# Optimization experiments

Hardware: AMD Instinct MI355X
Metric: run time of the kernel (lower is better)

## Reference

```python
import math, functools
import jax, jax.numpy as jnp
from jax import lax

D_MODEL = 1024
BATCH = 16
SEQ = 2048
DEPTH = 2
DEC_BATCH = 16
DEC_SEQ = 16
PAST_LEN = 2048

CHUNK = 64
HEAD_DIM = 64
N_MIXERS = 2
A_HEADS = 16
A_LEFT_CHUNKS = 8
A_REL_CLIP = 128
B_Q_HEADS = 16
B_KV_HEADS = 4
B_WINDOW = 128
B_LEFT_CHUNKS = B_WINDOW // CHUNK
D_FF = 2816
ROPE_THETA = 10000.0
LN_EPS = 1e-5
DEEPNORM_ALPHA = (2.0 * DEPTH) ** 0.25
DEEPNORM_BETA = (8.0 * DEPTH) ** -0.25
N_A_LAYERS = (DEPTH + 1) // 2
N_B_LAYERS = DEPTH // 2


def _layer_norm(x, g, b):
    xf = x.astype(jnp.float32)
    mu = jnp.mean(xf, axis=-1, keepdims=True)
    var = jnp.mean(jnp.square(xf - mu), axis=-1, keepdims=True)
    y = (xf - mu) * lax.rsqrt(var + LN_EPS) * g.astype(jnp.float32) + b.astype(jnp.float32)
    return y.astype(x.dtype)


def _post_norm(x, sub, g, b):
    return _layer_norm(DEEPNORM_ALPHA * x + sub, g, b)


def _swiglu(x, w_in, w_down):
    gate, up = jnp.split(x @ w_in, 2, axis=-1)
    return (jax.nn.silu(gate) * up) @ w_down


def _rope(x, pos):
    half = HEAD_DIM // 2
    inv = ROPE_THETA ** (-jnp.arange(half, dtype=jnp.float32) / half)
    ang = pos.astype(jnp.float32)[:, None] * inv[None, :]
    cos = jnp.cos(ang)[None, :, None, :]
    sin = jnp.sin(ang)[None, :, None, :]
    xf = x.astype(jnp.float32)
    x1, x2 = xf[..., :half], xf[..., half:]
    return jnp.concatenate([x1 * cos - x2 * sin, x2 * cos + x1 * sin], axis=-1).astype(x.dtype)


def _split_qkv(h, hq, hkv):
    bsz, t, _ = h.shape
    q, k, v = jnp.split(h, [hq * HEAD_DIM, (hq + hkv) * HEAD_DIM], axis=-1)
    return (q.reshape(bsz, t, hq, HEAD_DIM), k.reshape(bsz, t, hkv, HEAD_DIM),
            v.reshape(bsz, t, hkv, HEAD_DIM))


def _rel_bias(table, q_off, k_off):
    rel = jnp.clip(q_off[:, None] - k_off[None, :], -A_REL_CLIP, A_REL_CLIP) + A_REL_CLIP
    return table.astype(jnp.float32)[:, rel][:, None]


def _attend(q, k, v, valid, bias, sinks):
    s = jnp.einsum("bqhgd,bkhd->bhgqk", q, k, preferred_element_type=jnp.float32) * (HEAD_DIM ** -0.5)
    if bias is not None:
        s = s + bias
    if valid is not None:
        s = jnp.where(valid, s, -jnp.inf)
    if sinks is None:
        p = jax.nn.softmax(s, axis=-1)
    else:
        sk = sinks.astype(jnp.float32)[None, :, :, None, None]
        m = jnp.maximum(jnp.max(s, axis=-1, keepdims=True), sk)
        e = jnp.exp(s - m)
        p = e / (jnp.sum(e, axis=-1, keepdims=True) + jnp.exp(sk - m))
    return jnp.einsum("bhgqk,bkhd->bqhgd", p.astype(v.dtype), v)


def _band_attention(q, k, v, n_left, bias, sinks):
    bsz, s_len, hkv, g, hd = q.shape
    n_chunks = s_len // CHUNK
    pad = n_left * CHUNK
    band = pad + CHUNK
    kp = jnp.pad(k, ((0, 0), (pad, 0), (0, 0), (0, 0)))
    vp = jnp.pad(v, ((0, 0), (pad, 0), (0, 0), (0, 0)))
    qc = jnp.moveaxis(q.reshape(bsz, n_chunks, CHUNK, hkv, g, hd), 1, 0)
    offs = jnp.arange(band) - pad

    def one_chunk(args):
        c, qb = args
        start = c * CHUNK
        kb = lax.dynamic_slice_in_dim(kp, start, band, axis=1)
        vb = lax.dynamic_slice_in_dim(vp, start, band, axis=1)
        valid = (start + offs >= 0)[None, :]
        return _attend(qb, kb, vb, valid, bias, sinks)

    out = lax.map(one_chunk, (jnp.arange(n_chunks), qc))
    return jnp.moveaxis(out, 0, 1).reshape(bsz, s_len, hkv * g * hd)


def _mixer_a_prompt(x, w_qkv, w_o, table):
    bsz, s_len, _ = x.shape
    q, k, v = _split_qkv(x @ w_qkv, A_HEADS, A_HEADS)
    pad = A_LEFT_CHUNKS * CHUNK
    bias = _rel_bias(table, jnp.arange(CHUNK), jnp.arange(pad + CHUNK) - pad)
    o = _band_attention(q.reshape(bsz, s_len, A_HEADS, 1, HEAD_DIM), k, v, A_LEFT_CHUNKS, bias, None)
    keep = min(pad, s_len)
    return o @ w_o, k[:, s_len - keep:], v[:, s_len - keep:]


def _mixer_a_step(x, w_qkv, w_o, table, k_cache, v_cache):
    bsz, t, _ = x.shape
    q, k, v = _split_qkv(x @ w_qkv, A_HEADS, A_HEADS)
    lc = k_cache.shape[1]
    kk = jnp.concatenate([k_cache, k], axis=1)
    vv = jnp.concatenate([v_cache, v], axis=1)
    bias = _rel_bias(table, jnp.arange(t), jnp.arange(lc + t) - lc)
    o = _attend(q.reshape(bsz, t, A_HEADS, 1, HEAD_DIM), kk, vv, None, bias, None)
    return o.reshape(bsz, t, A_HEADS * HEAD_DIM) @ w_o, k, v


def _mixer_b_prompt(x, w_qkv, w_o, sinks):
    bsz, s_len, _ = x.shape
    q, k, v = _split_qkv(x @ w_qkv, B_Q_HEADS, B_KV_HEADS)
    pos = jnp.arange(s_len)
    q, k = _rope(q, pos), _rope(k, pos)
    g = B_Q_HEADS // B_KV_HEADS
    o = _band_attention(q.reshape(bsz, s_len, B_KV_HEADS, g, HEAD_DIM), k, v, B_LEFT_CHUNKS,
                        None, sinks.reshape(B_KV_HEADS, g))
    keep = min(B_WINDOW, s_len)
    return o @ w_o, k[:, s_len - keep:], v[:, s_len - keep:]


def _mixer_b_step(x, w_qkv, w_o, sinks, k_cache, v_cache):
    bsz, t, _ = x.shape
    q, k, v = _split_qkv(x @ w_qkv, B_Q_HEADS, B_KV_HEADS)
    pos = PAST_LEN + jnp.arange(t)
    q, k = _rope(q, pos), _rope(k, pos)
    g = B_Q_HEADS // B_KV_HEADS
    kk = jnp.concatenate([k_cache, k], axis=1)
    vv = jnp.concatenate([v_cache, v], axis=1)
    o = _attend(q.reshape(bsz, t, B_KV_HEADS, g, HEAD_DIM), kk, vv, None, None,
                sinks.reshape(B_KV_HEADS, g))
    return o.reshape(bsz, t, B_Q_HEADS * HEAD_DIM) @ w_o, k, v


def _macaron_layer(x, i, mixer, ln_g, ln_b, w_ffn_in, w_ffn_down):
    x = _post_norm(x, 0.5 * _swiglu(x, w_ffn_in[i, 0], w_ffn_down[i, 0]), ln_g[i, 0], ln_b[i, 0])
    m, k_new, v_new = mixer(x)
    x = _post_norm(x, m, ln_g[i, 1], ln_b[i, 1])
    x = _post_norm(x, 0.5 * _swiglu(x, w_ffn_in[i, 1], w_ffn_down[i, 1]), ln_g[i, 2], ln_b[i, 2])
    return x, k_new, v_new


def setup_inputs(seed: int = 0) -> dict:
    key = jax.random.key(seed)
    ks = jax.random.split(key, 16)
    f32 = jnp.float32

    def nrm(k, shape, scale):
        return scale * jax.random.normal(k, shape, f32)

    la = min(A_LEFT_CHUNKS * CHUNK, PAST_LEN)
    lb = min(B_WINDOW, PAST_LEN)
    qkv_b_cols = (B_Q_HEADS + 2 * B_KV_HEADS) * HEAD_DIM
    return {
        "x_prompt": nrm(ks[0], (BATCH, SEQ, D_MODEL), 1.0),
        "x_sample": nrm(ks[1], (DEC_BATCH, DEC_SEQ, D_MODEL), 1.0),
        "cache_a_k": nrm(ks[2], (N_A_LAYERS, DEC_BATCH, la, A_HEADS, HEAD_DIM), 1.0),
        "cache_a_v": nrm(ks[3], (N_A_LAYERS, DEC_BATCH, la, A_HEADS, HEAD_DIM), 1.0),
        "cache_b_k": nrm(ks[4], (N_B_LAYERS, DEC_BATCH, lb, B_KV_HEADS, HEAD_DIM), 1.0),
        "cache_b_v": nrm(ks[5], (N_B_LAYERS, DEC_BATCH, lb, B_KV_HEADS, HEAD_DIM), 1.0),
        "ln_g": 1.0 + nrm(ks[6], (DEPTH, 3, D_MODEL), 0.02),
        "ln_b": nrm(ks[7], (DEPTH, 3, D_MODEL), 0.02),
        "w_ffn_in": nrm(ks[8], (DEPTH, 2, D_MODEL, 2 * D_FF), D_MODEL ** -0.5),
        "w_ffn_down": nrm(ks[9], (DEPTH, 2, D_FF, D_MODEL), DEEPNORM_BETA * D_FF ** -0.5),
        "w_qkv_a": nrm(ks[10], (N_A_LAYERS, D_MODEL, 3 * A_HEADS * HEAD_DIM), D_MODEL ** -0.5),
        "w_o_a": nrm(ks[11], (N_A_LAYERS, A_HEADS * HEAD_DIM, D_MODEL),
                     DEEPNORM_BETA * (A_HEADS * HEAD_DIM) ** -0.5),
        "rel_bias_a": nrm(ks[12], (N_A_LAYERS, A_HEADS, 2 * A_REL_CLIP + 1), 0.5),
        "w_qkv_b": nrm(ks[13], (N_B_LAYERS, D_MODEL, qkv_b_cols), D_MODEL ** -0.5),
        "w_o_b": nrm(ks[14], (N_B_LAYERS, B_Q_HEADS * HEAD_DIM, D_MODEL),
                     DEEPNORM_BETA * (B_Q_HEADS * HEAD_DIM) ** -0.5),
        "sinks_b": nrm(ks[15], (N_B_LAYERS, B_Q_HEADS), 1.0),
    }


def reference(x_prompt, x_sample, cache_a_k, cache_a_v, cache_b_k, cache_b_v,
              ln_g, ln_b, w_ffn_in, w_ffn_down, w_qkv_a, w_o_a, rel_bias_a,
              w_qkv_b, w_o_b, sinks_b):
    xp, xs = x_prompt, x_sample
    ak_p, av_p, bk_p, bv_p = [], [], [], []
    ak_s, av_s, bk_s, bv_s = [], [], [], []
    for i in range(DEPTH):
        j = i // N_MIXERS
        if i % N_MIXERS == 0:
            mix_p = functools.partial(_mixer_a_prompt, w_qkv=w_qkv_a[j], w_o=w_o_a[j], table=rel_bias_a[j])
            mix_s = functools.partial(_mixer_a_step, w_qkv=w_qkv_a[j], w_o=w_o_a[j], table=rel_bias_a[j],
                                      k_cache=cache_a_k[j], v_cache=cache_a_v[j])
        else:
            mix_p = functools.partial(_mixer_b_prompt, w_qkv=w_qkv_b[j], w_o=w_o_b[j], sinks=sinks_b[j])
            mix_s = functools.partial(_mixer_b_step, w_qkv=w_qkv_b[j], w_o=w_o_b[j], sinks=sinks_b[j],
                                      k_cache=cache_b_k[j], v_cache=cache_b_v[j])
        xp, kp_new, vp_new = _macaron_layer(xp, i, mix_p, ln_g, ln_b, w_ffn_in, w_ffn_down)
        xs, ks_new, vs_new = _macaron_layer(xs, i, mix_s, ln_g, ln_b, w_ffn_in, w_ffn_down)
        if i % N_MIXERS == 0:
            ak_p.append(kp_new); av_p.append(vp_new); ak_s.append(ks_new); av_s.append(vs_new)
        else:
            bk_p.append(kp_new); bv_p.append(vp_new); bk_s.append(ks_new); bv_s.append(vs_new)
    return (xp, xs,
            jnp.stack(ak_p), jnp.stack(av_p), jnp.stack(bk_p), jnp.stack(bv_p),
            jnp.stack(ak_s), jnp.stack(av_s), jnp.stack(bk_s), jnp.stack(bv_s))
```

## Files before the change

### kernel.hip

```cpp
#include <hip/hip_runtime.h>
#include <hip/hip_cooperative_groups.h>
#include <cstdio>
#include <cstdint>
namespace cg = cooperative_groups;
namespace pg8 {
#define PG8_LAS __attribute__((address_space(3)))
typedef unsigned short bf16_t;
typedef short bf16x8 __attribute__((ext_vector_type(8)));
typedef float f32x4 __attribute__((ext_vector_type(4)));
typedef unsigned u32x4 __attribute__((ext_vector_type(4)));
constexpr int BM = 256, BK = 64, HALF = 128, HTB = HALF * BK * 2  , STAGE_BYTES = 8 * HTB, NXCD = 8, WGM = 8;

__host__ __device__ __forceinline__ int lds_byte(int r, int c) { const int st = (r >> 4) * 2 + (c >> 5), rr = r & 15, cc = c & 31, ob = rr * 64 + cc * 2; return st * 1024 + (ob ^ (((ob >> 9) & 1) << 5)); }
__host__ __device__ __forceinline__ void stage_rc(int b, int& R, int& C) { const int st = b / 1024, sb = b % 1024, swz = sb ^ (((sb >> 9) & 1) << 5); R = (st >> 1) * 16 + swz / 64; C = (st & 1) * 32 + (swz % 64) / 2; }
__host__ __device__ __forceinline__ int perm32(int rho) { const int n = rho >> 4, i = rho & 15; return 8 * (i >> 2) + 4 * n + (i & 3); }

struct Unit { int pm, pn; };
struct Gemm { const bf16_t* A; const bf16_t* Bt; int M, N, K; };

struct StaticOrder {
    int nM, nN, nwg, G, c;
    __host__ __device__ void init(int M, int N, int G_, int c_) { nM = M / BM; nN = N / BM; nwg = nM * nN; G = G_; c = c_; }
    __host__ __device__ bool next(int i, Unit& u) const {
        const long L = (long)i * G + c; if (L >= nwg) return false;
// ... 241 lines not shown
    __device__ __forceinline__ void row_op(const Ctx& cx, int pm, int pn, int wc, int row, int fq, const f32x4 (&v)[2][2]) const {
        const int col0 = pn * 256 + wc * 32 + 4 * fq;
        const bool first = (cx.stp == nullptr);
        float mean = 0.f, rstd = 1.f;
        if (!first) row_mean_rstd(cx.stp, row, fq, mean, rstd);
        const float* src = first ? (pm < 128 ? cx.xp + (unsigned)row * DM : cx.xs + (unsigned)(row - MP) * DM) : cx.Z + (unsigned)row * DM;
        float s = 0.f, q = 0.f;
#pragma unroll
        for (int bj = 0; bj < 2; ++bj)
#pragma unroll
            for (int n = 0; n < 2; ++n) {
                const int col = col0 + bj * 128 + n * 16;
                f32x4 x = *(const f32x4*)(src + col);
                if (!first) { const f32x4 gv = *(const f32x4*)(cx.g + col), bv = *(const f32x4*)(cx.b + col); x = (x - mean) * rstd * gv + bv; }
                const f32x4 zn = ALPHA * x + cs * v[bj][n];
                *(f32x4*)(cx.Z + (unsigned)row * DM + col) = zn;
                *(u32x2*)(cx.Zb + (unsigned)row * DM + col) = pk4(zn);
                s += (zn[0] + zn[1]) + (zn[2] + zn[3]);
                q += (zn[0] * zn[0] + zn[1] * zn[1]) + (zn[2] * zn[2] + zn[3] * zn[3]);
            }
        s += __shfl_xor(s, 16); s += __shfl_xor(s, 32); q += __shfl_xor(q, 16); q += __shfl_xor(q, 32);
        if (fq == 0) *(f32x2v*)(cx.stn + (unsigned)row * 32 + (pn * 4 + wc) * 2) = (f32x2v){s, q};
    }
    PG8_EPI_WALK()
};

struct EpiQkvA {
    static constexpr bool PERM = false, AFTER_DRAIN = false;
    int cnt;
    struct Ctx { const float* st; const float* c1; const float* c2; bf16_t* Q; bf16_t* Kp; bf16_t* Vtp; bf16_t* Ks; bf16_t* Vts; float* outp; };
    __device__ __forceinline__ Ctx ctx() const {
        unsigned char* wsp = get_args()->ws; Ctx c; c.outp = get_args()->out;
        c.st = (const float*)(wsp + ((cnt & 1) ? WS_STA : WS_STB)); c.c1 = (const float*)(wsp + WS_MISC) + MC_QKVA; c.c2 = c.c1 + 3072;
        c.Q = (bf16_t*)(wsp + WS_BIG); c.Kp = (bf16_t*)(wsp + WS_BIG + BIG_K); c.Vtp = (bf16_t*)(wsp + WS_BIG + BIG_VT); c.Ks = (bf16_t*)(wsp + WS_KSA); c.Vts = (bf16_t*)(wsp + WS_VTSA); return c; }
    __device__ __forceinline__ void row_op(const Ctx& cx, int pm, int pn, int wc, int row, int fq, const f32x4 (&va)[2][2]) const {
        const int typ = pn >> 2, hc0 = (pn & 3) * 256 + wc * 32 + 4 * fq, ns0 = pn * 256 + wc * 32 + 4 * fq;
        const bool sample = (pm == 128);
        float* okp = cx.outp + OUT_AKP; float* ovp = cx.outp + OUT_AVP; float* oks = cx.outp + OUT_AKS; float* ovs = cx.outp + OUT_AVS;
        float mean, rstd; row_mean_rstd(cx.st, row, fq, mean, rstd);
        int b, pos; if (!sample) { b = row >> 11; pos = row & 2047; } else { const int r = row - MP; b = r >> 4; pos = r & 15; }
#pragma unroll
        for (int bj = 0; bj < 2; ++bj)
#pragma unroll
            for (int n = 0; n < 2; ++n) {
                const int hc = hc0 + bj * 128 + n * 16;
                const f32x4 v = (va[bj][n] - mean * *(const f32x4*)(cx.c1 + ns0 + bj * 128 + n * 16)) * rstd + *(const f32x4*)(cx.c2 + ns0 + bj * 128 + n * 16);
                if (typ == 0) { *(u32x2*)(cx.Q + (unsigned)row * DM + hc) = pk4(v); }
                else if (typ == 1) {
                    if (!sample) { *(u32x2*)(cx.Kp + (unsigned)row * DM + hc) = pk4(v); if (pos >= 1536) *(f32x4*)(okp + ((unsigned)(b * 512 + pos - 1536) * DM + hc)) = v; }
                    else { *(u32x2*)(cx.Ks + ((unsigned)(b * 544 + 512 + pos) * DM + hc)) = pk4(v); *(f32x4*)(oks + ((unsigned)(b * 16 + pos) * DM + hc)) = v; }
                } else {
                    const int h = hc >> 6, d = hc & 63;
                    if (!sample) {
                        bf16_t* vt = cx.Vtp + ((unsigned)((b * 16 + h) * 64 + d) * 2048 + pos);
#pragma unroll
                        for (int j = 0; j < 4; ++j) vt[(unsigned)j * 2048] = (bf16_t)f2bf(v[j]);
                        if (pos >= 1536) *(f32x4*)(ovp + ((unsigned)(b * 512 + pos - 1536) * DM + hc)) = v;
                    } else {
                        bf16_t* vt = cx.Vts + ((unsigned)((b * 16 + h) * 64 + d) * 544 + 512 + pos);
#pragma unroll
                        for (int j = 0; j < 4; ++j) vt[(unsigned)j * 544] = (bf16_t)f2bf(v[j]);
                        *(f32x4*)(ovs + ((unsigned)(b * 16 + pos) * DM + hc)) = v;
                    }
                }
            }
    }
    PG8_EPI_WALK()
};

struct EpiQkvB {
    static constexpr bool PERM = false, AFTER_DRAIN = false;
    int cnt;
    struct Ctx { const float* st; const float* c1; const float* c2; const float* rope; bf16_t* Q; bf16_t* Kp; bf16_t* Vtp; bf16_t* Ks; bf16_t* Vts; float* outp; };
    __device__ __forceinline__ Ctx ctx() const {
        unsigned char* wsp = get_args()->ws; Ctx c; c.outp = get_args()->out;
        c.st = (const float*)(wsp + ((cnt & 1) ? WS_STA : WS_STB)); c.c1 = (const float*)(wsp + WS_MISC) + MC_QKVB; c.c2 = c.c1 + 1536; c.rope = (const float*)(wsp + WS_MISC) + MC_ROPE;
        c.Q = (bf16_t*)(wsp + WS_BIG); c.Kp = (bf16_t*)(wsp + WS_BIG + BIG_K); c.Vtp = (bf16_t*)(wsp + WS_BIG + BIG_VT); c.Ks = (bf16_t*)(wsp + WS_KSB); c.Vts = (bf16_t*)(wsp + WS_VTSB); return c; }
    __device__ __forceinline__ void row_op(const Ctx& cx, int pm, int pn, int wc, int row, int fq, const f32x4 (&va)[2][2]) const {
        const int ns0 = pn * 256 + wc * 32 + 4 * fq;
        const bool sample = (pm == 128);
        float* okp = cx.outp + OUT_BKP; float* ovp = cx.outp + OUT_BVP; float* oks = cx.outp + OUT_BKS; float* ovs = cx.outp + OUT_BVS;
        const int dlo = 16 * (wc & 1) + 4 * fq;
        float mean, rstd; row_mean_rstd(cx.st, row, fq, mean, rstd);
        int b, pos; if (!sample) { b = row >> 11; pos = row & 2047; } else { const int r = row - MP; b = r >> 4; pos = r & 15; }
        if (pn < 5) {
            const int rp = sample ? 2048 + pos : pos;
            const f32x4 cs0 = *(const f32x4*)(cx.rope + ((unsigned)rp * 32 + dlo) * 2), cs1 = *(const f32x4*)(cx.rope + ((unsigned)rp * 32 + dlo) * 2 + 4);
            const f32x4 cc = (f32x4){cs0[0], cs0[2], cs1[0], cs1[2]}, ss = (f32x4){cs0[1], cs0[3], cs1[1], cs1[3]};
#pragma unroll
            for (int bj = 0; bj < 2; ++bj) {
                const f32x4 x1 = (va[bj][0] - mean * *(const f32x4*)(cx.c1 + ns0 + bj * 128)) * rstd + *(const f32x4*)(cx.c2 + ns0 + bj * 128);
                const f32x4 x2 = (va[bj][1] - mean * *(const f32x4*)(cx.c1 + ns0 + bj * 128 + 16)) * rstd + *(const f32x4*)(cx.c2 + ns0 + bj * 128 + 16);
                const f32x4 lo = x1 * cc - x2 * ss, hi = x2 * cc + x1 * ss;
                const int hit = bj * 2 + (wc >> 1);
                if (pn < 4) {
                    const int hc = (pn * 4 + hit) * 64 + dlo;
                    *(u32x2*)(cx.Q + (unsigned)row * DM + hc) = pk4(lo); *(u32x2*)(cx.Q + (unsigned)row * DM + hc + 32) = pk4(hi);
                } else {
                    const int kc = hit * 64 + dlo;
                    if (!sample) {
                        *(u32x2*)(cx.Kp + (unsigned)row * 256 + kc) = pk4(lo); *(u32x2*)(cx.Kp + (unsigned)row * 256 + kc + 32) = pk4(hi);
                        if (pos >= 1920) { float* o = okp + ((unsigned)(b * 128 + pos - 1920) * 256 + kc); *(f32x4*)o = lo; *(f32x4*)(o + 32) = hi; }
                    } else {
                        bf16_t* kd = cx.Ks + ((unsigned)(b * 160 + 128 + pos) * 256 + kc); *(u32x2*)kd = pk4(lo); *(u32x2*)(kd + 32) = pk4(hi);
                        float* o = oks + ((unsigned)(b * 16 + pos) * 256 + kc); *(f32x4*)o = lo; *(f32x4*)(o + 32) = hi;
                    }
                }
            }
        } else {
#pragma unroll
            for (int bj = 0; bj < 2; ++bj)
#pragma unroll
                for (int n = 0; n < 2; ++n) {
                    const int hc = bj * 128 + wc * 32 + n * 16 + 4 * fq, kvh = hc >> 6, d = hc & 63;
                    const f32x4 v = (va[bj][n] - mean * *(const f32x4*)(cx.c1 + ns0 + bj * 128 + n * 16)) * rstd + *(const f32x4*)(cx.c2 + ns0 + bj * 128 + n * 16);
                    if (!sample) {
                        bf16_t* vt = cx.Vtp + ((unsigned)((b * 4 + kvh) * 64 + d) * 2048 + pos);
#pragma unroll
                        for (int j = 0; j < 4; ++j) vt[(unsigned)j * 2048] = (bf16_t)f2bf(v[j]);
                        if (pos >= 1920) *(f32x4*)(ovp + ((unsigned)(b * 128 + pos - 1920) * 256 + hc)) = v;
                    } else {
                        bf16_t* vt = cx.Vts + ((unsigned)((b * 4 + kvh) * 64 + d) * 160 + 128 + pos);
#pragma unroll
                        for (int j = 0; j < 4; ++j) vt[(unsigned)j * 160] = (bf16_t)f2bf(v[j]);
                        *(f32x4*)(ovs + ((unsigned)(b * 16 + pos) * 256 + hc)) = v;
                    }
                }
        }
    }
    PG8_EPI_WALK()
};

template <class Epi>
__device__ __forceinline__ void small_gemm(PG8_LAS unsigned char* lds, const bf16_t* A, const bf16_t* Bt, int N, int K, const Epi& E) {
    typedef float f32x16 __attribute__((ext_vector_type(16)));
    int tid_o = threadIdx.x; asm volatile("" : "+v"(tid_o));
    const int tid = tid_o, wid = __builtin_amdgcn_readfirstlane(tid >> 6), lane = tid & 63, r = lane & 31, h = lane >> 5;
    const int ntiles = 8 * (N / 64), ks = K / 8;
    PG8_LAS float* part = (PG8_LAS float*)lds;
    const typename Epi::Ctx cx = E.ctx();
    for (int tile = blockIdx.x; tile < ntiles; tile += gridDim.x) {
        const int tm = tile & 7, tn = tile >> 3, pn = tn >> 2, wc = tn & 3;
        const bf16_t* ap = A + (size_t)(MP + tm * 32 + r) * K + wid * ks + 8 * h;
        const bf16_t* bp0 = Bt + (size_t)(pn * 256 + wc * 32 + r) * K + wid * ks + 8 * h;
        const bf16_t* bp1 = bp0 + (size_t)128 * K;
        f32x16 acc0, acc1;
#pragma unroll
        for (int i = 0; i < 16; ++i) { acc0[i] = 0.f; acc1[i] = 0.f; }
#pragma unroll 2
        for (int k0 = 0; k0 < ks; k0 += 16) {
            const bf16x8 a = *(const bf16x8*)(ap + k0), b0 = *(const bf16x8*)(bp0 + k0), b1 = *(const bf16x8*)(bp1 + k0);
            acc0 = __builtin_amdgcn_mfma_f32_32x32x16_bf16(b0, a, acc0, 0, 0, 0);
            acc1 = __builtin_amdgcn_mfma_f32_32x32x16_bf16(b1, a, acc1, 0, 0, 0);
        }
#pragma unroll
        for (int g = 0; g < 4; ++g) {
            *(PG8_LAS f32x4*)(part + ((wid * 2 + 0) * 32 + r) * 36 + 8 * g + 4 * h) = (f32x4){acc0[4 * g], acc0[4 * g + 1], acc0[4 * g + 2], acc0[4 * g + 3]};
            *(PG8_LAS f32x4*)(part + ((wid * 2 + 1) * 32 + r) * 36 + 8 * g + 4 * h) = (f32x4){acc1[4 * g], acc1[4 * g + 1], acc1[4 * g + 2], acc1[4 * g + 3]};
        }
        __syncthreads();
        if (wid < 2) {
            const int fr = lane & 15, fq = lane >> 4, rr = wid * 16 + fr;
            f32x4 v[2][2];
#pragma unroll
            for (int bj = 0; bj < 2; ++bj)
#pragma unroll
                for (int n = 0; n < 2; ++n) {
                    f32x4 s = *(const PG8_LAS f32x4*)(part + ((0 * 2 + bj) * 32 + rr) * 36 + 16 * n + 4 * fq);
#pragma unroll
                    for (int w = 1; w < 8; ++w) s += *(const PG8_LAS f32x4*)(part + ((w * 2 + bj) * 32 + rr) * 36 + 16 * n + 4 * fq);
                    v[bj][n] = s;
                }
            E.row_op(cx, 128, pn, wc, MP + tm * 32 + rr, fq, v);
        }
        __syncthreads();
    }
}
}
template <bool MODE_A>
__device__ __forceinline__ void attn_wave(const bf16_t* Qrow0, int ldq, int nq, const bf16_t* Kb, int ldk, const bf16_t* Vt, int ldv,
                                          int kt0, int kt1, int nvalid, int qpos0, const float* tabg, LAS float* tab, float sink, bf16_t* Orow0, int ldo, int lane) {
    const int r = lane & 31, h = lane >> 5;
    const int qr = r < nq ? r : nq - 1;
    if (MODE_A) {
#pragma unroll
        for (int i = 0; i < 5; ++i) { const int idx = lane + 64 * i; if (idx < 257) tab[idx] = tabg[idx] * LOG2E; }
        asm volatile("s_waitcnt vmcnt(0) lgkmcnt(0)" ::: "memory");
    }
    bf16x8 qf[4];
#pragma unroll
    for (int s = 0; s < 4; ++s) qf[s] = *(const bf16x8*)(Qrow0 + (size_t)qr * ldq + 16 * s + 8 * h);
    const int pr = (r & ~12) | ((r & 4) << 1) | ((r & 8) >> 1);
    f32x16 O0, O1;
#pragma unroll
    for (int i = 0; i < 16; ++i) { O0[i] = 0.f; O1[i] = 0.f; }
    float mrun = MODE_A ? -1e30f : sink * LOG2E;
    float l = MODE_A ? 0.f : (h == 0 ? 1.f : 0.f);
    const float SC = 0.125f * LOG2E;
    const float tconst = MODE_A ? tab[256] : 0.f;
    const bf16_t* kbase = Kb + (size_t)pr * ldk + 8 * h;
    const bf16_t* vbase = Vt + (size_t)r * ldv + 8 * h;
#define ATT_LOAD(kt_, kf_, vf_) do { const int k0_ = (kt_) * 32; const bf16_t* kp_ = kbase + (size_t)k0_ * ldk; \
        _Pragma("unroll") for (int s = 0; s < 4; ++s) kf_[s] = *(const bf16x8*)(kp_ + 16 * s); \
        _Pragma("unroll") for (int dt = 0; dt < 2; ++dt) _Pragma("unroll") for (int s = 0; s < 2; ++s) vf_[dt][s] = *(const bf16x8*)(vbase + (size_t)(dt * 32) * ldv + k0_ + 16 * s); } while (0)
#define ATT_COMPUTE(kt_, kf_, vf_) do { const int k0 = (kt_) * 32; \
        f32x16 S; _Pragma("unroll") for (int i = 0; i < 16; ++i) S[i] = 0.f; \
        _Pragma("unroll") for (int s = 0; s < 4; ++s) S = __builtin_amdgcn_mfma_f32_32x32x16_bf16(kf_[s], qf[s], S, 0, 0, 0); \
        float t[16]; const int qp = qpos0 + r; \
        const bool farblk = MODE_A && (qpos0 - (k0 + 31) >= 128); \
        float mx = -1e30f; \
        _Pragma("unroll") for (int i = 0; i < 16; ++i) { \
            const int key = k0 + 16 * (i >> 3) + 8 * h + (i & 7); float bias = 0.f; \
            if (MODE_A) { if (farblk) bias = tconst; else { int rel = qp - key; rel = rel < -128 ? -128 : (rel > 128 ? 128 : rel); bias = tab[rel + 128]; } } \
            float v = S[i] * SC + bias; if (key >= nvalid) v = -1e30f; t[i] = v; mx = fmaxf(mx, v); } \
        mx = fmaxf(mx, __shfl_xor(mx, 32)); \
        const float mnew = fmaxf(mrun, mx); const float alpha = __builtin_amdgcn_exp2f(mrun - mnew); mrun = mnew; \
        float ps = 0.f; \
        _Pragma("unroll") for (int i = 0; i < 16; ++i) { t[i] = __builtin_amdgcn_exp2f(t[i] - mnew); ps += t[i]; } \
        l = l * alpha + ps; \
        _Pragma("unroll") for (int i = 0; i < 16; ++i) { O0[i] *= alpha; O1[i] *= alpha; } \
        bf16x8 pf[2]; \
        _Pragma("unroll") for (int s = 0; s < 2; ++s) { u32x4 w; w.x = pg8::cvt_pk_bf16(t[8 * s + 0], t[8 * s + 1]); w.y = pg8::cvt_pk_bf16(t[8 * s + 2], t[8 * s + 3]); \
            w.z = pg8::cvt_pk_bf16(t[8 * s + 4], t[8 * s + 5]); w.w = pg8::cvt_pk_bf16(t[8 * s + 6], t[8 * s + 7]); pf[s] = __builtin_bit_cast(bf16x8, w); } \
        O0 = __builtin_amdgcn_mfma_f32_32x32x16_bf16(vf_[0][0], pf[0], O0, 0, 0, 0); O0 = __builtin_amdgcn_mfma_f32_32x32x16_bf16(vf_[0][1], pf[1], O0, 0, 0, 0); \
        O1 = __builtin_amdgcn_mfma_f32_32x32x16_bf16(vf_[1][0], pf[0], O1, 0, 0, 0); O1 = __builtin_amdgcn_mfma_f32_32x32x16_bf16(vf_[1][1], pf[1], O1, 0, 0, 0); } while (0)
    bf16x8 kfa[4], vfa[2][2], kfb[4], vfb[2][2];
    ATT_LOAD(kt0, kfa, vfa);
    for (int kt = kt0; kt < kt1; kt += 2) {
        const int kn1 = kt + 1 < kt1 ? kt + 1 : kt;
        ATT_LOAD(kn1, kfb, vfb);
        ATT_COMPUTE(kt, kfa, vfa);
        if (kt + 1 < kt1) {
            const int kn2 = kt + 2 < kt1 ? kt + 2 : kt + 1;
            ATT_LOAD(kn2, kfa, vfa);
            ATT_COMPUTE(kt + 1, kfb, vfb);
        }
    }
#undef ATT_LOAD
#undef ATT_COMPUTE
    l += __shfl_xor(l, 32);
    const float inv = 1.0f / l;
    if (r < nq) {
        bf16_t* op = Orow0 + (size_t)r * ldo + 4 * h;
#pragma unroll
        for (int g = 0; g < 4; ++g) {
            f32x4 a = (f32x4){O0[4 * g], O0[4 * g + 1], O0[4 * g + 2], O0[4 * g + 3]} * inv;
            f32x4 b = (f32x4){O1[4 * g], O1[4 * g + 1], O1[4 * g + 2], O1[4 * g + 3]} * inv;
            *(u32x2*)(op + 8 * g) = pk4(a);
            *(u32x2*)(op + 32 + 8 * g) = pk4(b);
        }
    }
}

__device__ __forceinline__ void prep_weight_item(const float* W, int K, int N, int cb0, int cb1, const float* g, const float* b, bf16_t* Bt, int row0, float* c1, float* c2,
                                                 LAS float* scr, int lane, int kbeg, int kend) {
    const int c = lane & 31, col = c < 16 ? cb0 + c : cb1 + c - 16;
    float a1 = 0.f, a2 = 0.f;
    for (int k0 = kbeg; k0 < kend; k0 += 64) {
#pragma unroll 8
        for (int i = 0; i < 32; ++i) {
            const int kk = 2 * i + (lane >> 5);
            const float w = W[(size_t)(k0 + kk) * N + col];
            float v = w;
            if (g) { v = w * g[k0 + kk]; a2 += w * b[k0 + kk]; }
            v = bfround(v); a1 += v;
            scr[kk * 33 + c] = v;
        }
        asm volatile("s_waitcnt lgkmcnt(0)" ::: "memory");
        const int c8 = lane & 7;
#pragma unroll
        for (int j = 0; j < 4; ++j) {
            const int n = (lane >> 3) + 8 * j; const LAS float* s = scr + (8 * c8) * 33 + n;
            u32x4 o;
            o.x = (__builtin_bit_cast(unsigned, s[0 * 33]) >> 16) | (__builtin_bit_cast(unsigned, s[1 * 33]) & 0xffff0000u);
            o.y = (__builtin_bit_cast(unsigned, s[2 * 33]) >> 16) | (__builtin_bit_cast(unsigned, s[3 * 33]) & 0xffff0000u);
            o.z = (__builtin_bit_cast(unsigned, s[4 * 33]) >> 16) | (__builtin_bit_cast(unsigned, s[5 * 33]) & 0xffff0000u);
            o.w = (__builtin_bit_cast(unsigned, s[6 * 33]) >> 16) | (__builtin_bit_cast(unsigned, s[7 * 33]) & 0xffff0000u);
            *(u32x4*)(Bt + (size_t)(row0 + n) * K + k0 + 8 * c8) = o;
        }
        asm volatile("s_waitcnt lgkmcnt(0)" ::: "memory");
    }
    a1 += __shfl_xor(a1, 32); a2 += __shfl_xor(a2, 32);
    if (c1 && lane < 32) { atomicAdd(c1 + row0 + c, a1); atomicAdd(c2 + row0 + c, a2); }
}
constexpr int N_PHASES = 16;
#include <cstdint>
#include <cstdlib>
#include <vector>

#include <cstdint>
#include <cstdlib>
#include <vector>

#define XB_TMO      128
#define XB_XCNT(j)  (256  + 64 * (j))
#define XB_XSUB(j)  (1280 + 64 * (j))
#define XB_XGEN(j)  (2304 + 64 * (j))
#define XB_TOP      3328
#define XB_TOPGEN   3392
#define XCD_BAR_WORDS 3456
#define XB_SPIN_CAP (1u << 18)

__device__ __forceinline__ unsigned xb_ld(unsigned* p)              { return __hip_atomic_load(p, __ATOMIC_RELAXED, __HIP_MEMORY_SCOPE_AGENT); }
__device__ __forceinline__ unsigned xb_add(unsigned* p, unsigned v) { return __hip_atomic_fetch_add(p, v, __ATOMIC_RELAXED, __HIP_MEMORY_SCOPE_AGENT); }
// ... 173 lines not shown
                for (int e = 0; e < 8; ++e) v[e] = cav[((size_t)(b * 512 + p8 * 8 + e) * 16 + h) * 64 + d];
                o.x = pk2(v[0], v[1]); o.y = pk2(v[2], v[3]); o.z = pk2(v[4], v[5]); o.w = pk2(v[6], v[7]); }
            if (p8 < 64 || p8 >= 66) *(u32x4*)(Vtsa + ((size_t)((b * 16 + h) * 64 + d) * 544 + p8 * 8)) = o;
        }
        for (long i = gt; i < 16L * 160 * 32; i += NGT) {
            const int c8 = (int)(i & 31); const int bp = (int)(i >> 5); const int b = bp / 160, pos = bp % 160;
            u32x4 o = (u32x4){0u, 0u, 0u, 0u};
            if (pos < 128) { const float* src = cbk + ((size_t)(b * 128 + pos) * 256 + c8 * 8); const f32x4 a = *(const f32x4*)src, c = *(const f32x4*)(src + 4);
                o.x = pk2(a[0], a[1]); o.y = pk2(a[2], a[3]); o.z = pk2(c[0], c[1]); o.w = pk2(c[2], c[3]); }
            if (pos < 128 || pos >= 144) *(u32x4*)(Ksb + (size_t)bp * 256 + c8 * 8) = o;
        }
        for (long i = gt; i < 16L * 4 * 20 * 64; i += NGT) {
            const int d = (int)(i & 63); long t = i >> 6; const int p8 = (int)(t % 20); t /= 20; const int h = (int)(t & 3), b = (int)(t >> 2);
            u32x4 o = (u32x4){0u, 0u, 0u, 0u};
            if (p8 < 16) { float v[8];
#pragma unroll
                for (int e = 0; e < 8; ++e) v[e] = cbv[((size_t)(b * 128 + p8 * 8 + e) * 4 + h) * 64 + d];
                o.x = pk2(v[0], v[1]); o.y = pk2(v[2], v[3]); o.z = pk2(v[4], v[5]); o.w = pk2(v[6], v[7]); }
            if (p8 < 16 || p8 >= 18) *(u32x4*)(Vtsb + ((size_t)((b * 4 + h) * 64 + d) * 160 + p8 * 8)) = o;
        }
    }
    SEAM(0);

#pragma unroll 1
    for (int s = 0; s < 14; ++s) {
        if (IN(s + 1)) {
            const int L = s / 7, k = s % 7;
            const int c = 3 * L + (k > 1) + (k > 4);
            if (false) {}
#ifndef NO_SW
            else if (k == 0 || k == 5)
#pragma unroll 1
            for (int rep = 0; rep < ((PROBE_DUP & 2) ? 2 : 1); ++rep) {
                const int w = 2 * L + (k == 5);
                pg8::Gemm g{Zb, Win + (size_t)w * 2 * FF * DM, MP, 2 * FF, DM}; pg8::StaticOrder S; S.init(MP, 2 * FF, G, bid);
                pg8::EpiSwiglu E{w, c};
                pg8::small_gemm<pg8::EpiSwiglu>(lds, g.A, g.Bt, g.N, g.K, E);
                pg8::gemm_phase<pg8::EpiSwiglu, pg8::StaticOrder, true, true>(lds, g, S, E);
            }
#endif
#ifndef NO_RES
            else if (k == 1 || k == 6 || k == 4) {
                const bool wo = (k == 4);
                const bf16_t* Bt = wo ? (L == 0 ? Woa : Wob) : Wdn + (size_t)(2 * L + (k == 6)) * DM * FF;
                pg8::Gemm g{wo ? Qb : Hb, Bt, MP, DM, wo ? DM : FF}; pg8::StaticOrder S; S.init(MP, DM, G, bid);
                pg8::EpiResid E{c, wo ? 1.0f : 0.5f};
                pg8::small_gemm<pg8::EpiResid>(lds, g.A, g.Bt, g.N, g.K, E);
                pg8::gemm_phase<pg8::EpiResid, pg8::StaticOrder, true, true>(lds, g, S, E);
            }
#endif
#ifndef NO_QKV
            else if (k == 2)
#pragma unroll 1
            for (int rep = 0; rep < ((PROBE_DUP & 8) ? 2 : 1); ++rep) {
                if (L == 0) {
                    pg8::Gemm g{Zb, Wqkva, MP, 3072, DM}; pg8::StaticOrder S; S.init(MP, 3072, G, bid);
                    pg8::EpiQkvA E{c};
                    pg8::small_gemm<pg8::EpiQkvA>(lds, g.A, g.Bt, g.N, g.K, E);
                    pg8::gemm_phase<pg8::EpiQkvA, pg8::StaticOrder, true, true>(lds, g, S, E);
                } else {
                    pg8::Gemm g{Zb, Wqkvb, MP, 1536, DM}; pg8::StaticOrder S; S.init(MP, 1536, G, bid);
                    pg8::EpiQkvB E{c};
                    pg8::small_gemm<pg8::EpiQkvB>(lds, g.A, g.Bt, g.N, g.K, E);
                    pg8::gemm_phase<pg8::EpiQkvB, pg8::StaticOrder, true, true>(lds, g, S, E);
                }
            }
#endif
#ifndef NO_ATT
            else
#pragma unroll 1
            for (int rep = 0; rep < ((PROBE_DUP & 4) ? 2 : 1); ++rep) {
                bf16_t* Ob = ((PROBE_DUP & 4) && rep == 0) ? (bf16_t*)(WSP + 400 * MiB) : Qb;
                int lane_o = threadIdx.x & 63; asm volatile("" : "+v"(lane_o)); const int lane = lane_o;
                for (int bu = bid; bu < 2048 + 32; bu += G) {
                    if (L == 0) {
                        if (bu < 2048) { const int b = bu >> 7, h = (bu >> 3) & 15, chunk = (bu & 7) * 4 + (wave >> 1), half = wave & 1;
                            const size_t row0 = (size_t)b * 2048 + chunk * 64 + half * 32;
                            attn_wave<true>(Qb + row0 * DM + h * 64, DM, 32, Kpb + (size_t)b * 2048 * DM + h * 64, DM, Vtpb + (size_t)((b * 16 + h) * 64) * 2048, 2048,
                                            (chunk > 8 ? chunk - 8 : 0) * 2, (chunk + 1) * 2, 1 << 30, chunk * 64 + half * 32, relb + h * 257, (LAS float*)(lds + wave * 2048), 0.f, Ob + row0 * DM + h * 64, DM, lane);
                        } else { const int wu = (bu - 2048) * 8 + wave, b = wu >> 4, h = wu & 15; const size_t row0 = (size_t)MP + b * 16;
                            attn_wave<true>(Qb + row0 * DM + h * 64, DM, 16, Ksa + (size_t)b * 544 * DM + h * 64, DM, Vtsa + (size_t)((b * 16 + h) * 64) * 544, 544,
                                            0, 17, 528, 512, relb + h * 257, (LAS float*)(lds + wave * 2048), 0.f, Ob + row0 * DM + h * 64, DM, lane);
                        }
                    } else {
                        if (bu < 2048) { const int b = bu >> 7, kvh = (bu >> 5) & 3, chunk = bu & 31, qh = kvh * 4 + (wave >> 1), half = wave & 1;
                            const size_t row0 = (size_t)b * 2048 + chunk * 64 + half * 32;
                            attn_wave<false>(Qb + row0 * DM + qh * 64, DM, 32, Kpb + (size_t)b * 2048 * 256 + kvh * 64, 256, Vtpb + (size_t)((b * 4 + kvh) * 64) * 2048, 2048,
                                             (chunk > 2 ? chunk - 2 : 0) * 2, (chunk + 1) * 2, 1 << 30, 0, nullptr, nullptr, sinks[qh], Ob + row0 * DM + qh * 64, DM, lane);
                        } else { const int wu = (bu - 2048) * 8 + wave, b = wu >> 4, qh = wu & 15, kvh = qh >> 2; const size_t row0 = (size_t)MP + b * 16;
                            attn_wave<false>(Qb + row0 * DM + qh * 64, DM, 16, Ksb + (size_t)b * 160 * 256 + kvh * 64, 256, Vtsb + (size_t)((b * 4 + kvh) * 64) * 160, 160,
                                             0, 5, 144, 0, nullptr, nullptr, sinks[qh], Ob + row0 * DM + qh * 64, DM, lane);
                        }
                    }
                }
            }
#endif
        }
        SEAM(s + 1);
    }
    if (IN(15)) {
        const int gw = bid * 8 + wave, NGW = G * 8;
        const float* g = ln_g + 5 * DM; const float* b = ln_b + 5 * DM;
        f32x4 gv[4], bv[4];
#pragma unroll
        for (int j = 0; j < 4; ++j) { gv[j] = *(const f32x4*)(g + 4 * lane + 256 * j); bv[j] = *(const f32x4*)(b + 4 * lane + 256 * j); }
        for (int row = gw; row < MT; row += NGW) {
            float* zr = out + (size_t)row * DM + 4 * lane;
            f32x4 v[4]; float s = 0.f;
#pragma unroll
            for (int j = 0; j < 4; ++j) { v[j] = *(const f32x4*)(zr + 256 * j); s += (v[j][0] + v[j][1]) + (v[j][2] + v[j][3]); }
            const float mean = wave_sum(s) * (1.0f / DM); float s2 = 0.f;
#pragma unroll
            for (int j = 0; j < 4; ++j) { v[j] = v[j] - mean; s2 += (v[j][0] * v[j][0] + v[j][1] * v[j][1]) + (v[j][2] * v[j][2] + v[j][3] * v[j][3]); }
            const float rstd = 1.0f / sqrtf(wave_sum(s2) * (1.0f / DM) + 1e-5f);
#pragma unroll
            for (int j = 0; j < 4; ++j) *(f32x4*)(zr + 256 * j) = v[j] * rstd * gv[j] + bv[j];
        }
    }
#undef IN
#undef SEAM
}

#undef AIN
#undef x_p
#undef x_s
#undef cak
#undef cav
#undef cbk
#undef cbv
#undef ln_g
#undef ln_b
#undef w_in
#undef w_dn
#undef w_qkva
#undef w_oa
#undef relb
#undef w_qkvb
#undef w_ob
#undef sinks
#undef out
#undef WSP
#undef Win
#undef Wdn
#undef Wqkva
#undef Woa
// ... 46 lines not shown
```

Baseline: 4.374 ms.

## Stage prompt attention K/V chunks in shared LDS across waves, drop V transpose

Prompt-path attention is restructured so each block loads K/V chunks cooperatively into swizzled LDS slots, using a rotating ring for mixer A and three slots for mixer B. All 8 waves (several query chunks or heads) then reuse those slots instead of each wave streaming K and V from global memory itself. The QKV epilogue now writes prompt V row-major with packed stores rather than transposed scalar stores, and the transpose happens while writing into LDS. The sample-path attention loop is simplified with a pair-count loop, clamped loads and a compile-time mask flag. In exchange the kernel adds block-wide barriers and more LDS use per block.

```diff
diff --git a/kernel.hip b/kernel.hip
--- a/kernel.hip
+++ b/kernel.hip
@@ -317,9 +317,7 @@
                 } else {
                     const int h = hc >> 6, d = hc & 63;
                     if (!sample) {
-                        bf16_t* vt = cx.Vtp + ((unsigned)((b * 16 + h) * 64 + d) * 2048 + pos);
-#pragma unroll
-                        for (int j = 0; j < 4; ++j) vt[(unsigned)j * 2048] = (bf16_t)f2bf(v[j]);
+                        *(u32x2*)(cx.Vtp + (unsigned)row * DM + hc) = pk4(v);
                         if (pos >= 1536) *(f32x4*)(ovp + ((unsigned)(b * 512 + pos - 1536) * DM + hc)) = v;
                     } else {
                         bf16_t* vt = cx.Vts + ((unsigned)((b * 16 + h) * 64 + d) * 544 + 512 + pos);
@@ -380,9 +378,7 @@
                     const int hc = bj * 128 + wc * 32 + n * 16 + 4 * fq, kvh = hc >> 6, d = hc & 63;
                     const f32x4 v = (va[bj][n] - mean * *(const f32x4*)(cx.c1 + ns0 + bj * 128 + n * 16)) * rstd + *(const f32x4*)(cx.c2 + ns0 + bj * 128 + n * 16);
                     if (!sample) {
-                        bf16_t* vt = cx.Vtp + ((unsigned)((b * 4 + kvh) * 64 + d) * 2048 + pos);
-#pragma unroll
-                        for (int j = 0; j < 4; ++j) vt[(unsigned)j * 2048] = (bf16_t)f2bf(v[j]);
+                        *(u32x2*)(cx.Vtp + (unsigned)row * 256 + hc) = pk4(v);
                         if (pos >= 1920) *(f32x4*)(ovp + ((unsigned)(b * 128 + pos - 1920) * 256 + hc)) = v;
                     } else {
                         bf16_t* vt = cx.Vts + ((unsigned)((b * 4 + kvh) * 64 + d) * 160 + 128 + pos);
@@ -442,9 +438,9 @@
     }
 }
 }
-template <bool MODE_A>
+template <bool MODE_A, bool MASK>
 __device__ __forceinline__ void attn_wave(const bf16_t* Qrow0, int ldq, int nq, const bf16_t* Kb, int ldk, const bf16_t* Vt, int ldv,
-                                          int kt0, int kt1, int nvalid, int qpos0, const float* tabg, LAS float* tab, float sink, bf16_t* Orow0, int ldo, int lane) {
+                                          int kt0, int npairs, int ktl, int nvalid, int qpos0, const float* tabg, LAS float* tab, float sink, bf16_t* Orow0, int ldo, int lane) {
     const int r = lane & 31, h = lane >> 5;
     const int qr = r < nq ? r : nq - 1;
     if (MODE_A) {
@@ -462,22 +458,23 @@
     float mrun = MODE_A ? -1e30f : sink * LOG2E;
     float l = MODE_A ? 0.f : (h == 0 ? 1.f : 0.f);
     const float SC = 0.125f * LOG2E;
-    const float tconst = MODE_A ? tab[256] : 0.f;
     const bf16_t* kbase = Kb + (size_t)pr * ldk + 8 * h;
     const bf16_t* vbase = Vt + (size_t)r * ldv + 8 * h;
-#define ATT_LOAD(kt_, kf_, vf_) do { const int k0_ = (kt_) * 32; const bf16_t* kp_ = kbase + (size_t)k0_ * ldk; \
+    const int relb0 = qpos0 + r - 8 * h;
+#define ATT_LOAD(kt_, kf_, vf_) do { const int kc_ = (kt_) < ktl ? (kt_) : ktl; const int k0_ = kc_ * 32; const bf16_t* kp_ = kbase + (size_t)k0_ * ldk; \
         _Pragma("unroll") for (int s = 0; s < 4; ++s) kf_[s] = *(const bf16x8*)(kp_ + 16 * s); \
         _Pragma("unroll") for (int dt = 0; dt < 2; ++dt) _Pragma("unroll") for (int s = 0; s < 2; ++s) vf_[dt][s] = *(const bf16x8*)(vbase + (size_t)(dt * 32) * ldv + k0_ + 16 * s); } while (0)
 #define ATT_COMPUTE(kt_, kf_, vf_) do { const int k0 = (kt_) * 32; \
         f32x16 S; _Pragma("unroll") for (int i = 0; i < 16; ++i) S[i] = 0.f; \
         _Pragma("unroll") for (int s = 0; s < 4; ++s) S = __builtin_amdgcn_mfma_f32_32x32x16_bf16(kf_[s], qf[s], S, 0, 0, 0); \
-        float t[16]; const int qp = qpos0 + r; \
-        const bool farblk = MODE_A && (qpos0 - (k0 + 31) >= 128); \
+        float t[16]; const int relt = relb0 - k0; const int keyb = k0 + 8 * h; \
         float mx = -1e30f; \
         _Pragma("unroll") for (int i = 0; i < 16; ++i) { \
-            const int key = k0 + 16 * (i >> 3) + 8 * h + (i & 7); float bias = 0.f; \
-            if (MODE_A) { if (farblk) bias = tconst; else { int rel = qp - key; rel = rel < -128 ? -128 : (rel > 128 ? 128 : rel); bias = tab[rel + 128]; } } \
-            float v = S[i] * SC + bias; if (key >= nvalid) v = -1e30f; t[i] = v; mx = fmaxf(mx, v); } \
+            float v; \
+            if (MODE_A) { int rel = relt - (16 * (i >> 3) + (i & 7)); rel = rel < -128 ? -128 : (rel > 128 ? 128 : rel); v = S[i] * SC + tab[rel + 128]; } \
+            else v = S[i] * SC; \
+            if (MASK) { if (keyb + 16 * (i >> 3) + (i & 7) >= nvalid) v = -1e30f; } \
+            t[i] = v; mx = fmaxf(mx, v); } \
         mx = fmaxf(mx, __shfl_xor(mx, 32)); \
         const float mnew = fmaxf(mrun, mx); const float alpha = __builtin_amdgcn_exp2f(mrun - mnew); mrun = mnew; \
         float ps = 0.f; \
@@ -491,15 +488,13 @@
         O1 = __builtin_amdgcn_mfma_f32_32x32x16_bf16(vf_[1][0], pf[0], O1, 0, 0, 0); O1 = __builtin_amdgcn_mfma_f32_32x32x16_bf16(vf_[1][1], pf[1], O1, 0, 0, 0); } while (0)
     bf16x8 kfa[4], vfa[2][2], kfb[4], vfb[2][2];
     ATT_LOAD(kt0, kfa, vfa);
-    for (int kt = kt0; kt < kt1; kt += 2) {
-        const int kn1 = kt + 1 < kt1 ? kt + 1 : kt;
-        ATT_LOAD(kn1, kfb, vfb);
+#pragma unroll 1
+    for (int p = 0; p < npairs; ++p) {
+        const int kt = kt0 + 2 * p;
+        ATT_LOAD(kt + 1, kfb, vfb);
         ATT_COMPUTE(kt, kfa, vfa);
-        if (kt + 1 < kt1) {
-            const int kn2 = kt + 2 < kt1 ? kt + 2 : kt + 1;
-            ATT_LOAD(kn2, kfa, vfa);
-            ATT_COMPUTE(kt + 1, kfb, vfb);
-        }
+        ATT_LOAD(kt + 2, kfa, vfa);
+        ATT_COMPUTE(kt + 1, kfb, vfb);
     }
 #undef ATT_LOAD
 #undef ATT_COMPUTE
@@ -515,6 +510,143 @@
             *(u32x2*)(op + 32 + 8 * g) = pk4(b);
         }
     }
+}
+
+struct AttState { f32x16 O0, O1; float mrun, l; };
+template <bool MODE_A>
+__device__ __forceinline__ void att_tile_lds(AttState& st, const bf16x8 (&qf)[4], LAS unsigned char* slot, int tile, int relt, LAS float* tab, int pr, int r, int h) {
+    const float SC = 0.125f * LOG2E;
+    const int key = tile * 32 + pr;
+    LAS unsigned char* krow = slot + key * 128; const int ksw = (key >> 1) & 7;
+    bf16x8 kf[4], vf[2][2];
+#pragma unroll
+    for (int s = 0; s < 4; ++s) kf[s] = *(LAS bf16x8*)(krow + (((2 * s + h) ^ ksw) << 4));
+#pragma unroll
+    for (int dt = 0; dt < 2; ++dt) { const int d = dt * 32 + r; LAS unsigned char* vrow = slot + 8192 + d * 128; const int vsw = (d >> 1) & 7;
+#pragma unroll
+        for (int s = 0; s < 2; ++s) vf[dt][s] = *(LAS bf16x8*)(vrow + (((tile * 4 + 2 * s + h) ^ vsw) << 4)); }
+    f32x16 S;
+#pragma unroll
+    for (int i = 0; i < 16; ++i) S[i] = 0.f;
+#pragma unroll
+    for (int s = 0; s < 4; ++s) S = __builtin_amdgcn_mfma_f32_32x32x16_bf16(kf[s], qf[s], S, 0, 0, 0);
+    float t[16]; float mx = -1e30f;
+#pragma unroll
+    for (int i = 0; i < 16; ++i) {
+        float v;
+        if (MODE_A) { int rel = relt - (16 * (i >> 3) + (i & 7)); rel = rel < -128 ? -128 : (rel > 128 ? 128 : rel); v = S[i] * SC + tab[rel + 128]; }
+        else v = S[i] * SC;
+        t[i] = v; mx = fmaxf(mx, v);
+    }
+    mx = fmaxf(mx, __shfl_xor(mx, 32));
+    const float mnew = fmaxf(st.mrun, mx); const float alpha = __builtin_amdgcn_exp2f(st.mrun - mnew); st.mrun = mnew;
+    float ps = 0.f;
+#pragma unroll
+    for (int i = 0; i < 16; ++i) { t[i] = __builtin_amdgcn_exp2f(t[i] - mnew); ps += t[i]; }
+    st.l = st.l * alpha + ps;
+#pragma unroll
+    for (int i = 0; i < 16; ++i) { st.O0[i] *= alpha; st.O1[i] *= alpha; }
+    bf16x8 pf[2];
+#pragma unroll
+    for (int s = 0; s < 2; ++s) { u32x4 w; w.x = pg8::cvt_pk_bf16(t[8 * s + 0], t[8 * s + 1]); w.y = pg8::cvt_pk_bf16(t[8 * s + 2], t[8 * s + 3]);
+        w.z = pg8::cvt_pk_bf16(t[8 * s + 4], t[8 * s + 5]); w.w = pg8::cvt_pk_bf16(t[8 * s + 6], t[8 * s + 7]); pf[s] = __builtin_bit_cast(bf16x8, w); }
+    st.O0 = __builtin_amdgcn_mfma_f32_32x32x16_bf16(vf[0][0], pf[0], st.O0, 0, 0, 0); st.O0 = __builtin_amdgcn_mfma_f32_32x32x16_bf16(vf[0][1], pf[1], st.O0, 0, 0, 0);
+    st.O1 = __builtin_amdgcn_mfma_f32_32x32x16_bf16(vf[1][0], pf[0], st.O1, 0, 0, 0); st.O1 = __builtin_amdgcn_mfma_f32_32x32x16_bf16(vf[1][1], pf[1], st.O1, 0, 0, 0);
+}
+__device__ __forceinline__ void att_chunk_write(LAS unsigned char* slot, const u32x4& kreg, const u32x4& vreg, int tid) {
+    const int key = tid >> 3, c16 = tid & 7;
+    *(LAS u32x4*)(slot + key * 128 + ((c16 ^ ((key >> 1) & 7)) << 4)) = kreg;
+    const unsigned vw[4] = {vreg.x, vreg.y, vreg.z, vreg.w};
+#pragma unroll
+    for (int j = 0; j < 8; ++j) { const int d = c16 * 8 + j;
+        *(LAS unsigned short*)(slot + 8192 + d * 128 + ((((key >> 3) ^ ((d >> 1) & 7)) << 4)) + (key & 7) * 2) = (unsigned short)((j & 1) ? (vw[j >> 1] >> 16) : (vw[j >> 1] & 0xffffu)); }
+}
+__device__ __forceinline__ void att_store_o(const AttState& st, bf16_t* Orow0, int ldo, int r, int h) {
+    float l = st.l; l += __shfl_xor(l, 32);
+    const float inv = 1.0f / l;
+    bf16_t* op = Orow0 + (size_t)r * ldo + 4 * h;
+#pragma unroll
+    for (int g = 0; g < 4; ++g) {
+        f32x4 a = (f32x4){st.O0[4 * g], st.O0[4 * g + 1], st.O0[4 * g + 2], st.O0[4 * g + 3]} * inv;
+        f32x4 b = (f32x4){st.O1[4 * g], st.O1[4 * g + 1], st.O1[4 * g + 2], st.O1[4 * g + 3]} * inv;
+        *(u32x2*)(op + 8 * g) = pk4(a);
+        *(u32x2*)(op + 32 + 8 * g) = pk4(b);
+    }
+}
+__device__ __forceinline__ void attn_block_a(LAS unsigned char* lds, const bf16_t* Q, const bf16_t* K, const bf16_t* V, bf16_t* O, const float* tabg, int b, int hd, int c0, int tid, int wave, int lane) {
+    const int r = lane & 31, h = lane >> 5, j = wave >> 1, half = wave & 1;
+    const int pr = (r & ~12) | ((r & 4) << 1) | ((r & 8) >> 1);
+    LAS float* tab = (LAS float*)(lds + 6 * 16384 + wave * 2048);
+    __syncthreads();
+#pragma unroll
+    for (int i = 0; i < 5; ++i) { const int idx = lane + 64 * i; if (idx < 257) tab[idx] = tabg[idx] * LOG2E; }
+    const size_t rowb = (size_t)b * 2048;
+    const bf16_t* kg = K + (rowb + (tid >> 3)) * DM + hd * 64 + (tid & 7) * 8;
+    const bf16_t* vg = V + (rowb + (tid >> 3)) * DM + hd * 64 + (tid & 7) * 8;
+#pragma unroll
+    for (int i = 0; i < 4; ++i) { const int kc = c0 - 8 + i;
+        if (kc >= 0) { const u32x4 kr = *(const u32x4*)(kg + (size_t)kc * 64 * DM), vr = *(const u32x4*)(vg + (size_t)kc * 64 * DM); att_chunk_write(lds + ((kc + 18) % 6) * 16384, kr, vr, tid); } }
+    const size_t qrow = rowb + (size_t)(c0 + j) * 64 + half * 32;
+    bf16x8 qf[4];
+#pragma unroll
+    for (int s = 0; s < 4; ++s) qf[s] = *(const bf16x8*)(Q + (qrow + r) * DM + hd * 64 + 16 * s + 8 * h);
+    AttState st;
+#pragma unroll
+    for (int i = 0; i < 16; ++i) { st.O0[i] = 0.f; st.O1[i] = 0.f; }
+    st.mrun = -1e30f; st.l = 0.f;
+    asm volatile("s_waitcnt vmcnt(0) lgkmcnt(0)" ::: "memory");
+    __syncthreads();
+#pragma unroll 1
+    for (int p = 0; p < 9; ++p) {
+        const int kn = c0 - 4 + p;
+        const bool ld = (kn >= 0) && (p < 8);
+        u32x4 kr = (u32x4){0u, 0u, 0u, 0u}, vr = (u32x4){0u, 0u, 0u, 0u};
+        if (ld) { kr = *(const u32x4*)(kg + (size_t)kn * 64 * DM); vr = *(const u32x4*)(vg + (size_t)kn * 64 * DM); }
+        const int kc = c0 + j - 8 + p;
+        if (kc >= 0) {
+            LAS unsigned char* slot = lds + ((kc + 18) % 6) * 16384;
+            const int relt0 = (c0 + j - kc) * 64 + half * 32 + r - 8 * h;
+            att_tile_lds<true>(st, qf, slot, 0, relt0, tab, pr, r, h);
+            att_tile_lds<true>(st, qf, slot, 1, relt0 - 32, tab, pr, r, h);
+        }
+        if (ld) att_chunk_write(lds + ((kn + 18) % 6) * 16384, kr, vr, tid);
+        asm volatile("s_waitcnt lgkmcnt(0)" ::: "memory");
+        __syncthreads();
+    }
+    att_store_o(st, O + qrow * DM + hd * 64, DM, r, h);
+}
+__device__ __forceinline__ void attn_block_b(LAS unsigned char* lds, const bf16_t* Q, const bf16_t* K, const bf16_t* V, bf16_t* O, const float* sinks_, int b, int kvh, int c, int tid, int wave, int lane) {
+    const int r = lane & 31, h = lane >> 5, qh = kvh * 4 + (wave >> 1), half = wave & 1;
+    const int pr = (r & ~12) | ((r & 4) << 1) | ((r & 8) >> 1);
+    const size_t rowb = (size_t)b * 2048;
+    const bf16_t* kg = K + (rowb + (tid >> 3)) * 256 + kvh * 64 + (tid & 7) * 8;
+    const bf16_t* vg = V + (rowb + (tid >> 3)) * 256 + kvh * 64 + (tid & 7) * 8;
+    u32x4 kr[3], vr[3];
+#pragma unroll
+    for (int i = 0; i < 3; ++i) { const int kc = c - 2 + i; kr[i] = (u32x4){0u, 0u, 0u, 0u}; vr[i] = kr[i];
+        if (kc >= 0) { kr[i] = *(const u32x4*)(kg + (size_t)kc * 64 * 256); vr[i] = *(const u32x4*)(vg + (size_t)kc * 64 * 256); } }
+    const size_t qrow = rowb + (size_t)c * 64 + half * 32;
+    bf16x8 qf[4];
+#pragma unroll
+    for (int s = 0; s < 4; ++s) qf[s] = *(const bf16x8*)(Q + (qrow + r) * DM + qh * 64 + 16 * s + 8 * h);
+    const float sink = sinks_[qh];
+    __syncthreads();
+#pragma unroll
+    for (int i = 0; i < 3; ++i) if (c - 2 + i >= 0) att_chunk_write(lds + i * 16384, kr[i], vr[i], tid);
+    AttState st;
+#pragma unroll
+    for (int i = 0; i < 16; ++i) { st.O0[i] = 0.f; st.O1[i] = 0.f; }
+    st.mrun = sink * LOG2E; st.l = (h == 0) ? 1.f : 0.f;
+    asm volatile("s_waitcnt lgkmcnt(0)" ::: "memory");
+    __syncthreads();
+#pragma unroll 1
+    for (int i = 0; i < 3; ++i) {
+        if (c - 2 + i >= 0) {
+            att_tile_lds<false>(st, qf, lds + i * 16384, 0, 0, nullptr, pr, r, h);
+            att_tile_lds<false>(st, qf, lds + i * 16384, 1, 0, nullptr, pr, r, h);
+        }
+    }
+    att_store_o(st, O + qrow * DM + qh * 64, DM, r, h);
 }
 
 __device__ __forceinline__ void prep_weight_item(const float* W, int K, int N, int cb0, int cb1, const float* g, const float* b, bf16_t* Bt, int row0, float* c1, float* c2,
@@ -794,7 +926,7 @@
 #ifndef NO_QKV
             else if (k == 2)
 #pragma unroll 1
-            for (int rep = 0; rep < ((PROBE_DUP & 8) ? 2 : 1); ++rep) {
+            for (int rep = 0; rep < ((PROBE_DUP & 16) ? 2 : 1); ++rep) {
                 if (L == 0) {
                     pg8::Gemm g{Zb, Wqkva, MP, 3072, DM}; pg8::StaticOrder S; S.init(MP, 3072, G, bid);
                     pg8::EpiQkvA E{c};
@@ -813,26 +945,19 @@
 #pragma unroll 1
             for (int rep = 0; rep < ((PROBE_DUP & 4) ? 2 : 1); ++rep) {
                 bf16_t* Ob = ((PROBE_DUP & 4) && rep == 0) ? (bf16_t*)(WSP + 400 * MiB) : Qb;
-                int lane_o = threadIdx.x & 63; asm volatile("" : "+v"(lane_o)); const int lane = lane_o;
+                int tid_o2 = threadIdx.x; asm volatile("" : "+v"(tid_o2)); const int tid2 = tid_o2, lane = tid2 & 63;
                 for (int bu = bid; bu < 2048 + 32; bu += G) {
-                    if (L == 0) {
-                        if (bu < 2048) { const int b = bu >> 7, h = (bu >> 3) & 15, chunk = (bu & 7) * 4 + (wave >> 1), half = wave & 1;
-                            const size_t row0 = (size_t)b * 2048 + chunk * 64 + half * 32;
-                            attn_wave<true>(Qb + row0 * DM + h * 64, DM, 32, Kpb + (size_t)b * 2048 * DM + h * 64, DM, Vtpb + (size_t)((b * 16 + h) * 64) * 2048, 2048,
-                                            (chunk > 8 ? chunk - 8 : 0) * 2, (chunk + 1) * 2, 1 << 30, chunk * 64 + half * 32, relb + h * 257, (LAS float*)(lds + wave * 2048), 0.f, Ob + row0 * DM + h * 64, DM, lane);
-                        } else { const int wu = (bu - 2048) * 8 + wave, b = wu >> 4, h = wu & 15; const size_t row0 = (size_t)MP + b * 16;
-                            attn_wave<true>(Qb + row0 * DM + h * 64, DM, 16, Ksa + (size_t)b * 544 * DM + h * 64, DM, Vtsa + (size_t)((b * 16 + h) * 64) * 544, 544,
-                                            0, 17, 528, 512, relb + h * 257, (LAS float*)(lds + wave * 2048), 0.f, Ob + row0 * DM + h * 64, DM, lane);
-                        }
+                    if (bu < 2048) {
+                        if (L == 0) attn_block_a(lds, Qb, Kpb, Vtpb, Ob, relb + ((bu >> 3) & 15) * 257, bu >> 7, (bu >> 3) & 15, (bu & 7) * 4, tid2, wave, lane);
+                        else attn_block_b(lds, Qb, Kpb, Vtpb, Ob, sinks, bu >> 7, (bu >> 5) & 3, bu & 31, tid2, wave, lane);
                     } else {
-                        if (bu < 2048) { const int b = bu >> 7, kvh = (bu >> 5) & 3, chunk = bu & 31, qh = kvh * 4 + (wave >> 1), half = wave & 1;
-                            const size_t row0 = (size_t)b * 2048 + chunk * 64 + half * 32;
-                            attn_wave<false>(Qb + row0 * DM + qh * 64, DM, 32, Kpb + (size_t)b * 2048 * 256 + kvh * 64, 256, Vtpb + (size_t)((b * 4 + kvh) * 64) * 2048, 2048,
-                                             (chunk > 2 ? chunk - 2 : 0) * 2, (chunk + 1) * 2, 1 << 30, 0, nullptr, nullptr, sinks[qh], Ob + row0 * DM + qh * 64, DM, lane);
-                        } else { const int wu = (bu - 2048) * 8 + wave, b = wu >> 4, qh = wu & 15, kvh = qh >> 2; const size_t row0 = (size_t)MP + b * 16;
-                            attn_wave<false>(Qb + row0 * DM + qh * 64, DM, 16, Ksb + (size_t)b * 160 * 256 + kvh * 64, 256, Vtsb + (size_t)((b * 4 + kvh) * 64) * 160, 160,
-                                             0, 5, 144, 0, nullptr, nullptr, sinks[qh], Ob + row0 * DM + qh * 64, DM, lane);
-                        }
+                        __syncthreads();
+                        const int wu = (bu - 2048) * 8 + wave, b = wu >> 4, h = wu & 15; const size_t row0 = (size_t)MP + b * 16;
+                        if (L == 0) attn_wave<true, true>(Qb + row0 * DM + h * 64, DM, 16, Ksa + (size_t)b * 544 * DM + h * 64, DM, Vtsa + (size_t)((b * 16 + h) * 64) * 544, 544,
+                                                          0, 9, 16, 528, 512, relb + h * 257, (LAS float*)(lds + 6 * 16384 + wave * 2048), 0.f, Ob + row0 * DM + h * 64, DM, lane);
+                        else { const int kvh = h >> 2;
+                               attn_wave<false, true>(Qb + row0 * DM + h * 64, DM, 16, Ksb + (size_t)b * 160 * 256 + kvh * 64, 256, Vtsb + (size_t)((b * 4 + kvh) * 64) * 160, 160,
+                                                      0, 3, 4, 144, 0, nullptr, nullptr, sinks[h], Ob + row0 * DM + h * 64, DM, lane); }
                     }
                 }
             }
```

New measurement: 4.185 ms. 1.05x faster.
